# Kernel optimization log

Measured on AMD Instinct MI355X. Metric: run time of the kernel, lower is better.

Reference implementation:

```python
"""Hybrid bidirectional encoder trunk: DEPTH post-norm DeepNorm layers.

Token-mixing sub-layer: one combined input projection whose output columns are
partitioned into three parallel head groups that all read the same input:
  * Hyena order-2 gated long convolution (512 channels, 8 groups x 64): centred
    width-3 short conv on (v, x1, x2), bidirectional implicit filters of length
    SEQ from a Sin-FFN over sinusoidal position features times an exponential
    decay window, applied by FFT with zero padding to 2L;
  * differential attention (4 heads, q/k halves of dim 64, values of dim 128,
    rotary theta=10000 on the full q/k head dim, learned lambda, per-head RMS
    sub-norm, swept over 128-query blocks);
  * memory cross-attention (4 heads of dim 128) into 256 memory tokens.
Group outputs are concatenated (1536) and mapped by one output projection:
  x <- LayerNorm(alpha * x + mix(x)).
Channel sub-layer: gated MLP with a centred width-3 depthwise conv between the
up-projection and the SiLU gate:  x <- LayerNorm(alpha * x + ffn(x)).

Inputs: x (BATCH, SEQ, D_MODEL), mem (BATCH, 256, D_MODEL), per-layer weights
stacked on a leading DEPTH axis.  Output: (BATCH, SEQ, D_MODEL).
"""
import math
import jax
import jax.numpy as jnp
from jax import lax

D_MODEL = 1024
BATCH = 16
SEQ = 2048
DEPTH = 1

MEM_TOKENS = 256
HYENA_WIDTH = 512
HYENA_ORDER = 2
FILTER_EMB = 33
FILTER_HIDDEN = 64
FILTER_OUT_SCALE = 0.1
HYENA_TARGET = 1e-2
HYENA_FAST_DECAY_PCT = 0.3
HYENA_SLOW_DECAY_PCT = 1.5
HYENA_MIN_DECAY = math.log(HYENA_TARGET) / HYENA_FAST_DECAY_PCT
HYENA_MAX_DECAY = math.log(HYENA_TARGET) / HYENA_SLOW_DECAY_PCT
DIFF_HEADS = 4
DIFF_HEAD_DIM = 64
DIFF_WIDTH = DIFF_HEADS * 2 * DIFF_HEAD_DIM
MEM_HEADS = 4
MEM_HEAD_DIM = 128
MEM_WIDTH = MEM_HEADS * MEM_HEAD_DIM
MIX_WIDTH = HYENA_WIDTH + DIFF_WIDTH + MEM_WIDTH
IN_WIDTH = 3 * HYENA_WIDTH + 3 * DIFF_WIDTH + MEM_WIDTH
D_FF = 2816
SHORT_CONV = 3
ROPE_THETA = 10000.0
Q_BLOCK = 128
LN_EPS = 1e-5
RMS_EPS = 1e-5
DEEPNORM_ALPHA = (2.0 * DEPTH) ** 0.25
DEEPNORM_BETA = (8.0 * DEPTH) ** -0.25


def layer_norm(x, g, b):
    xf = x.astype(jnp.float32)
    mu = jnp.mean(xf, axis=-1, keepdims=True)
    xc = xf - mu
    var = jnp.mean(xc * xc, axis=-1, keepdims=True)
    return (xc * lax.rsqrt(var + LN_EPS) * g.astype(jnp.float32) + b.astype(jnp.float32)).astype(x.dtype)


def dwconv3(x, w, b):
    xp = jnp.pad(x, ((0, 0), (1, 1), (0, 0)))
    return xp[:, :-2] * w[0] + xp[:, 1:-1] * w[1] + xp[:, 2:] * w[2] + b


def rope_tables(seq_len, dim):
    inv_freq = ROPE_THETA ** (-jnp.arange(0, dim, 2, dtype=jnp.float32) / dim)
    ang = jnp.arange(seq_len, dtype=jnp.float32)[:, None] * inv_freq[None, :]
    ang = jnp.concatenate([ang, ang], axis=-1)
    return jnp.cos(ang), jnp.sin(ang)


def apply_rope(t, cos, sin):
    half = t.shape[-1] // 2
    tf = t.astype(jnp.float32)
    rot = jnp.concatenate([-tf[..., half:], tf[..., :half]], axis=-1)
    return (tf * cos + rot * sin).astype(t.dtype)


def hyena_filter_spectrum(seq_len, w1, b1, freq, w2, b2, w3):
    '''rfft of the bidirectional implicit filters laid out on 2L points: (L+1, ORDER, C).'''
    f32 = jnp.float32
    t = jnp.linspace(0.0, 1.0, seq_len, dtype=f32)[:, None]
    bands = (FILTER_EMB - 1) // 2
    fr = jnp.linspace(1e-4, bands - 1, bands, dtype=f32)[None, :]
    w = 2.0 * math.pi * jnp.arange(seq_len, dtype=f32)[:, None] / seq_len
    z = jnp.concatenate([t, jnp.cos(fr * w), -jnp.sin(fr * w)], axis=-1)
    freq = freq.astype(f32)
    h = jnp.sin(freq * (z @ w1.astype(f32) + b1.astype(f32)))
    h = jnp.sin(freq * (h @ w2.astype(f32) + b2.astype(f32)))
    h = h @ w3.astype(f32)
    deltas = jnp.abs(jnp.linspace(HYENA_MIN_DECAY, HYENA_MAX_DECAY, HYENA_WIDTH, dtype=f32))
    decay = jnp.exp(-t * deltas[None, :])
    h = h.reshape(seq_len, HYENA_ORDER, 2, HYENA_WIDTH) * decay[:, None, None, :]
    h_fwd, h_bwd = h[:, :, 0], h[:, :, 1]
    k = jnp.concatenate([h_fwd, jnp.zeros_like(h_fwd[:1]), h_bwd[:0:-1]], axis=0)
    return jnp.fft.rfft(k, axis=0)


def fft_long_conv(z, k_f, bias):
    L = z.shape[1]
    z_f = jnp.fft.rfft(z, n=2 * L, axis=1)
    y = jnp.fft.irfft(z_f * k_f[None], n=2 * L, axis=1)[:, :L]
    return y + z * bias


def hyena_mixer(u, conv_w, conv_b, k_f, bias):
    u = dwconv3(u, conv_w, conv_b).astype(jnp.float32)
    v, x1, x2 = jnp.split(u, 3, axis=-1)
    bias = bias.astype(jnp.float32)
    z = x1 * fft_long_conv(v, k_f[:, 0], bias[0])
    z = x2 * fft_long_conv(z, k_f[:, 1], bias[1])
    return z


def diff_attention(q, k, v, lam_params, subln_g, lambda_init):
    B, S = q.shape[0], q.shape[1]
    d = DIFF_HEAD_DIM
    cos, sin = rope_tables(S, d)
    q = apply_rope(jnp.transpose(q, (0, 2, 3, 1, 4)), cos, sin)
    k = apply_rope(jnp.transpose(k, (0, 2, 3, 1, 4)), cos, sin)
    v = jnp.transpose(v, (0, 2, 1, 3))
    lp = lam_params.astype(jnp.float32)
    lam = jnp.exp(jnp.sum(lp[0] * lp[1])) - jnp.exp(jnp.sum(lp[2] * lp[3])) + lambda_init
    scale = d ** -0.5
    n_blk = S // Q_BLOCK
    q_blocks = jnp.moveaxis(q.reshape(B, DIFF_HEADS, 2, n_blk, Q_BLOCK, d), 3, 0)

    def attend(q_blk):
        s = jnp.einsum('bhcqd,bhckd->bhcqk', q_blk, k).astype(jnp.float32) * scale
        p = jax.nn.softmax(s, axis=-1)
        a = p[:, :, 0] - lam * p[:, :, 1]
        return jnp.einsum('bhqk,bhke->bhqe', a.astype(v.dtype), v)

    o = lax.map(attend, q_blocks)
    o = jnp.moveaxis(o, 0, 2).reshape(B, DIFF_HEADS, S, 2 * d)
    of = o.astype(jnp.float32)
    of = of * lax.rsqrt(jnp.mean(of * of, axis=-1, keepdims=True) + RMS_EPS)
    of = of * subln_g.astype(jnp.float32) * (1.0 - lambda_init)
    return jnp.transpose(of, (0, 2, 1, 3)).reshape(B, S, DIFF_WIDTH).astype(v.dtype)


def memory_attention(q, mem, w_kv):
    B, S = q.shape[0], q.shape[1]
    M = mem.shape[1]
    q = q.reshape(B, S, MEM_HEADS, MEM_HEAD_DIM)
    kv = mem @ w_kv
    k, v = jnp.split(kv, 2, axis=-1)
    k = k.reshape(B, M, MEM_HEADS, MEM_HEAD_DIM)
    v = v.reshape(B, M, MEM_HEADS, MEM_HEAD_DIM)
    s = jnp.einsum('bshd,bmhd->bhsm', q, k).astype(jnp.float32) * (MEM_HEAD_DIM ** -0.5)
    p = jax.nn.softmax(s, axis=-1)
    o = jnp.einsum('bhsm,bmhd->bshd', p.astype(v.dtype), v)
    return o.reshape(B, S, MEM_WIDTH)


def setup_inputs(seed: int = 0) -> dict:
    key = jax.random.key(seed)
    ks = jax.random.split(key, 24)
    f32 = jnp.float32

    def nrm(k, shape, scale):
        return jax.random.normal(k, shape, f32) * scale

    L = DEPTH
    return {
        'x': nrm(ks[0], (BATCH, SEQ, D_MODEL), 1.0),
        'mem': nrm(ks[1], (BATCH, MEM_TOKENS, D_MODEL), 1.0),
        'w_in': nrm(ks[2], (L, D_MODEL, IN_WIDTH), D_MODEL ** -0.5),
        'hy_conv_w': nrm(ks[3], (L, SHORT_CONV, 3 * HYENA_WIDTH), SHORT_CONV ** -0.5),
        'hy_conv_b': nrm(ks[4], (L, 3 * HYENA_WIDTH), 0.02),
        'hy_w1': nrm(ks[5], (L, FILTER_EMB, FILTER_HIDDEN), FILTER_EMB ** -0.5),
        'hy_b1': nrm(ks[6], (L, FILTER_HIDDEN), 0.1),
        'hy_freq': 1.0 + nrm(ks[7], (L, FILTER_HIDDEN), 0.1),
        'hy_w2': nrm(ks[8], (L, FILTER_HIDDEN, FILTER_HIDDEN), FILTER_HIDDEN ** -0.5),
        'hy_b2': nrm(ks[9], (L, FILTER_HIDDEN), 0.1),
        'hy_w3': nrm(ks[10], (L, FILTER_HIDDEN, 2 * HYENA_ORDER * HYENA_WIDTH), FILTER_OUT_SCALE * FILTER_HIDDEN ** -0.5),
        'hy_bias': nrm(ks[11], (L, HYENA_ORDER, HYENA_WIDTH), 0.5),
        'diff_lambda': nrm(ks[12], (L, 4, DIFF_HEAD_DIM), 0.1),
        'diff_subln_g': 1.0 + nrm(ks[13], (L, 2 * DIFF_HEAD_DIM), 0.02),
        'mem_w_kv': nrm(ks[14], (L, D_MODEL, 2 * MEM_WIDTH), D_MODEL ** -0.5),
        'w_out': nrm(ks[15], (L, MIX_WIDTH, D_MODEL), DEEPNORM_BETA * MIX_WIDTH ** -0.5),
        'ln1_g': 1.0 + nrm(ks[16], (L, D_MODEL), 0.02),
        'ln1_b': nrm(ks[17], (L, D_MODEL), 0.02),
        'ffn_w_up': nrm(ks[18], (L, D_MODEL, 2 * D_FF), D_MODEL ** -0.5),
        'ffn_conv_w': nrm(ks[19], (L, SHORT_CONV, 2 * D_FF), SHORT_CONV ** -0.5),
        'ffn_conv_b': nrm(ks[20], (L, 2 * D_FF), 0.02),
        'ffn_w_down': nrm(ks[21], (L, D_FF, D_MODEL), DEEPNORM_BETA * D_FF ** -0.5),
        'ln2_g': 1.0 + nrm(ks[22], (L, D_MODEL), 0.02),
        'ln2_b': nrm(ks[23], (L, D_MODEL), 0.02),
    }


def reference(x, mem, w_in, hy_conv_w, hy_conv_b, hy_w1, hy_b1, hy_freq, hy_w2, hy_b2, hy_w3,
              hy_bias, diff_lambda, diff_subln_g, mem_w_kv, w_out, ln1_g, ln1_b,
              ffn_w_up, ffn_conv_w, ffn_conv_b, ffn_w_down, ln2_g, ln2_b):
    B, S = x.shape[0], x.shape[1]
    s1 = 3 * HYENA_WIDTH
    s2 = s1 + DIFF_WIDTH
    s3 = s2 + DIFF_WIDTH
    s4 = s3 + DIFF_WIDTH
    for l in range(DEPTH):
        lambda_init = 0.8 - 0.6 * math.exp(-0.3 * l)
        proj = x @ w_in[l]
        hy_u, dq, dk, dv, mq = jnp.split(proj, [s1, s2, s3, s4], axis=-1)
        k_f = hyena_filter_spectrum(S, hy_w1[l], hy_b1[l], hy_freq[l], hy_w2[l], hy_b2[l], hy_w3[l])
        y_h = hyena_mixer(hy_u, hy_conv_w[l], hy_conv_b[l], k_f, hy_bias[l]).astype(x.dtype)
        y_d = diff_attention(dq.reshape(B, S, DIFF_HEADS, 2, DIFF_HEAD_DIM),
                             dk.reshape(B, S, DIFF_HEADS, 2, DIFF_HEAD_DIM),
                             dv.reshape(B, S, DIFF_HEADS, 2 * DIFF_HEAD_DIM),
                             diff_lambda[l], diff_subln_g[l], lambda_init)
        y_m = memory_attention(mq, mem, mem_w_kv[l])
        mix = jnp.concatenate([y_h, y_d, y_m], axis=-1) @ w_out[l]
        x = layer_norm(DEEPNORM_ALPHA * x + mix, ln1_g[l], ln1_b[l])
        h = dwconv3(x @ ffn_w_up[l], ffn_conv_w[l], ffn_conv_b[l])
        g, u = jnp.split(h, 2, axis=-1)
        y = (jax.nn.silu(g) * u) @ ffn_w_down[l]
        x = layer_norm(DEEPNORM_ALPHA * x + y, ln2_g[l], ln2_b[l])
    return x
```

## Files before the change

### kernel.hip

```cpp
#include <hip/hip_runtime.h>
#include <hip/hip_cooperative_groups.h>
#include <cstdio>
#include <cstdint>
namespace cg = cooperative_groups;
#define LAS __attribute__((address_space(3)))
namespace pg8 {
#define PG8_LAS __attribute__((address_space(3)))
typedef unsigned short bf16_t;
typedef short bf16x8 __attribute__((ext_vector_type(8)));
typedef float f32x4 __attribute__((ext_vector_type(4)));
typedef unsigned u32x4 __attribute__((ext_vector_type(4)));
constexpr int BM = 256, BK = 64, HALF = 128, HTB = HALF * BK * 2  , STAGE_BYTES = 8 * HTB, NXCD = 8, WGM = 8;

__host__ __device__ __forceinline__ int lds_byte(int r, int c) { const int st = (r >> 4) * 2 + (c >> 5), rr = r & 15, cc = c & 31, ob = rr * 64 + cc * 2; return st * 1024 + (ob ^ (((ob >> 9) & 1) << 5)); }
__host__ __device__ __forceinline__ void stage_rc(int b, int& R, int& C) { const int st = b / 1024, sb = b % 1024, swz = sb ^ (((sb >> 9) & 1) << 5); R = (st >> 1) * 16 + swz / 64; C = (st & 1) * 32 + (swz % 64) / 2; }
__host__ __device__ __forceinline__ int perm32(int rho) { const int n = rho >> 4, i = rho & 15; return 8 * (i >> 2) + 4 * n + (i & 3); }

struct Unit { int pm, pn; };
struct Gemm { const bf16_t* A; const bf16_t* Bt; int M, N, K; };

struct StaticOrder {
    int nM, nN, nwg, G, c;
    __host__ __device__ void init(int M, int N, int G_, int c_) { nM = M / BM; nN = N / BM; nwg = nM * nN; G = G_; c = c_; }
    __host__ __device__ bool next(int i, Unit& u) const {
// ... 105 lines not shown
#pragma unroll
                for (int m = 0; m < 4; ++m)
#pragma unroll
                    for (int n = 0; n < 2; ++n) acc[a][b][m][n] = (f32x4){0.f, 0.f, 0.f, 0.f};
        cur = nxt; cA = nA; cB = nB; ++ui;
        if constexpr (ALIGN_EPI) { if (wr == 1) PG8_BAR; }
    }
    PG8_WAIT_V(0);
    if constexpr (!ALIGN_EPI) { if (wr == 0) PG8_BAR; }
    PG8_BAR;
    if constexpr (Epi::AFTER_DRAIN) { E.fused(acc, cur, wr, wc, fr, fq, lds, wid, lane); S.done(cur); }
#undef PG8_SA
#undef PG8_SB
#undef PG8_STAGE
#undef PG8_LDA
#undef PG8_LDB
#undef PG8_MMA
#undef PG8_WAIT_V
#undef PG8_WAIT_L
#undef PG8_BAR
#undef PG8_SCHED
}
}

using pg8::bf16_t; using pg8::bf16x8; using pg8::f32x4; using pg8::u32x4;
typedef float f32x16 __attribute__((ext_vector_type(16)));
typedef unsigned u32x2 __attribute__((ext_vector_type(2)));
typedef short bf16x4 __attribute__((ext_vector_type(4)));

constexpr int NB = 16, SEQ = 2048, DM = 1024, NT = NB * SEQ, MEMT = 256, NMT = NB * MEMT, HW = 512, INW = 3584, DFF = 2816, MIXW = 1536;
constexpr float ALPHA = 1.189207115002721f;
constexpr float LN_EPS = 1e-5f, RMS_EPS = 1e-5f;
constexpr int NTHR = 512, NWAVE = 8;
constexpr int LDS_BYTES = 143360;

constexpr size_t MiB = 1048576;
constexpr size_t WS_WALL = 0;
constexpr size_t WS_WKV  = 7 * MiB;
constexpr size_t WS_WOUT = 9 * MiB;
constexpr size_t WS_WUP  = 12 * MiB;
constexpr size_t WS_WDN  = 23 * MiB;
constexpr size_t WS_ROPE = 29 * MiB;
constexpr size_t WS_STAT = 29 * MiB + 524288;
constexpr size_t WS_XB   = 30 * MiB;
constexpr size_t WS_X1B  = 30 * MiB;
constexpr size_t WS_HTD  = 94 * MiB;
constexpr size_t WS_MEMB = 110 * MiB;
constexpr size_t WS_QKM  = 118 * MiB;
constexpr size_t WS_HT   = 214 * MiB;
constexpr size_t WS_KMEM = 342 * MiB;
constexpr size_t WS_VMT  = 346 * MiB;
constexpr size_t WS_KF   = 350 * MiB;
constexpr size_t WS_MIX  = 382 * MiB;
constexpr size_t WS_HH   = 96 * MiB;
constexpr size_t WS_ACT  = 272 * MiB;
constexpr size_t WS_BAR  = 478 * MiB;
constexpr size_t WS_END  = 478 * MiB + 65536;

__device__ __forceinline__ unsigned pk2(float lo, float hi) { unsigned r; asm volatile("v_cvt_pk_bf16_f32 %0, %1, %2" : "=v"(r) : "v"(lo), "v"(hi)); return r; }
__device__ __forceinline__ float bf2f(bf16_t v) { return __uint_as_float((unsigned)v << 16); }
__device__ __forceinline__ float lo2f(unsigned v) { return __uint_as_float(v << 16); }
__device__ __forceinline__ float hi2f(unsigned v) { return __uint_as_float(v & 0xffff0000u); }
#define LDS_WAIT() asm volatile("s_waitcnt lgkmcnt(0)" ::: "memory")

#ifndef FFT_HOST
#define FFT_FN __device__ __forceinline__
#define FFT_SYNC() __syncthreads()
// ... 116 lines not shown
            for (int m = 0; m < 4; ++m) { const int row = row0 + ai * 128 + m * 16; bf16_t* rowp = O + (size_t)row * MIXW + col0;
#pragma unroll
                for (int bj = 0; bj < 2; ++bj) { f32x4 v0 = acc[ai][bj][m][0], v1 = acc[ai][bj][m][1];
                    if (rot) { const int pos = row & (SEQ - 1), i0 = ((col0 + bj * 128) & 63) >> 1;
                        const f32x4* rp = (const f32x4*)(rope + pos * 32 + i0); const f32x4 r0 = rp[0], r1 = rp[1];
                        f32x4 o0, o1;
                        o0[0] = v0[0] * r0[0] - v0[1] * r0[1]; o0[1] = v0[1] * r0[0] + v0[0] * r0[1];
                        o0[2] = v0[2] * r0[2] - v0[3] * r0[3]; o0[3] = v0[3] * r0[2] + v0[2] * r0[3];
                        o1[0] = v1[0] * r1[0] - v1[1] * r1[1]; o1[1] = v1[1] * r1[0] + v1[0] * r1[1];
                        o1[2] = v1[2] * r1[2] - v1[3] * r1[3]; o1[3] = v1[3] * r1[2] + v1[2] * r1[3];
                        v0 = o0; v1 = o1; }
                    u32x4 w; w.x = pk2(v0[0], v0[1]); w.y = pk2(v0[2], v0[3]); w.z = pk2(v1[0], v1[1]); w.w = pk2(v1[2], v1[3]);
                    *(u32x4*)(rowp + bj * 128) = w; } }
    }
};
struct EpiRes {
    static constexpr bool PERM = false, AFTER_DRAIN = false;
    const float* X; float* O;
    __device__ __forceinline__ void operator()(const f32x4 (&acc)[2][2][4][2], const pg8::Unit& u, int wr, int wc, int fr, int fq) const {
        const int row0 = u.pm * 256 + wr * 64 + fr, col0 = u.pn * 256 + wc * 32 + 4 * fq;
#pragma unroll
        for (int ai = 0; ai < 2; ++ai)
#pragma unroll
            for (int m = 0; m < 4; ++m) { const size_t ro = (size_t)(row0 + ai * 128 + m * 16) * DM;
#pragma unroll
                for (int bj = 0; bj < 2; ++bj)
#pragma unroll
                    for (int n = 0; n < 2; ++n) { const int c = col0 + bj * 128 + 16 * n;
                        const f32x4 xv = *(const f32x4*)(X + ro + c); *(f32x4*)(O + ro + c) = acc[ai][bj][m][n] + xv * ALPHA; } }
    }
};
struct EpiRes2 {
    static constexpr bool PERM = false, AFTER_DRAIN = false;
    float* O; const float2* stat; const float* g; const float* b;
    __device__ __forceinline__ void operator()(const f32x4 (&acc)[2][2][4][2], const pg8::Unit& u, int wr, int wc, int fr, int fq) const {
        const int row0 = u.pm * 256 + wr * 64 + fr, col0 = u.pn * 256 + wc * 32 + 4 * fq;
#pragma unroll
        for (int bj = 0; bj < 2; ++bj)
#pragma unroll
            for (int n = 0; n < 2; ++n) { const int c = col0 + bj * 128 + 16 * n;
                const f32x4 gv = *(const f32x4*)(g + c), bv = *(const f32x4*)(b + c);
#pragma unroll
                for (int ai = 0; ai < 2; ++ai)
#pragma unroll
                    for (int m = 0; m < 4; ++m) { const int row = row0 + ai * 128 + m * 16; const float2 st = stat[row];
                        float* p = O + (size_t)row * DM + c; const f32x4 r1 = *(const f32x4*)p;
                        const f32x4 x1 = (r1 - st.x) * st.y * gv + bv; *(f32x4*)p = acc[ai][bj][m][n] + x1 * ALPHA; } }
    }
};


struct FfnOrder : pg8::StaticOrder {
    __device__ __forceinline__ long a_off(const pg8::Unit& u, size_t) const { return ((long)u.pm * 254 - 1) * (long)(DM * 2); }
};
constexpr int FFN_MT = 130;
constexpr int XCH_OFF = 131072 + 1024;
__device__ __forceinline__ float dpp_ror1(float v)  { return __int_as_float(__builtin_amdgcn_update_dpp(0, __float_as_int(v), 0x121, 0xF, 0xF, false)); }
__device__ __forceinline__ float dpp_ror15(float v) { return __int_as_float(__builtin_amdgcn_update_dpp(0, __float_as_int(v), 0x12F, 0xF, 0xF, false)); }
struct EpiFfn {
    static constexpr bool PERM = true, AFTER_DRAIN = false;
    bf16_t* ACT; const float* cw; const float* cb; LAS unsigned char* lds;
    __device__ __forceinline__ void operator()(const f32x4 (&acc)[2][2][4][2], const pg8::Unit& u, int wr, int wc, int fr, int fq) const {
        LAS float* XC = (LAS float*)(lds + XCH_OFF);
        const int colw = wc * 32 + 8 * fq;
        if (fr == 0 || fr == 15) {
            const int edge = (fr == 15) ? 1 : 0, m = (fr == 15) ? 3 : 0;
#pragma unroll
            for (int ai = 0; ai < 2; ++ai)
#pragma unroll
                for (int bj = 0; bj < 2; ++bj)
#pragma unroll
                    for (int n = 0; n < 2; ++n) { const f32x4 v = (m == 0) ? acc[ai][bj][0][n] : acc[ai][bj][3][n];
                        *(LAS f32x4*)(XC + ((ai * 2 + wr) * 2 + edge) * 256 + bj * 128 + colw + 4 * n) = v; }
        }
        asm volatile("s_waitcnt lgkmcnt(0)" ::: "memory"); __builtin_amdgcn_s_barrier(); asm volatile("" ::: "memory");
        const int slot0 = wr * 64 + fr, row_base = u.pm * 254 - 1;
#pragma unroll
        for (int bj = 0; bj < 2; ++bj) {
            const int gc = (u.pn * 256 + bj * 128 + colw) >> 1;
            f32x4 wg[3], wu[3];
#pragma unroll
            for (int j = 0; j < 3; ++j) { wg[j] = *(const f32x4*)(cw + (size_t)j * (2 * DFF) + gc); wu[j] = *(const f32x4*)(cw + (size_t)j * (2 * DFF) + DFF + gc); }
            const f32x4 bg = *(const f32x4*)(cb + gc), bu = *(const f32x4*)(cb + DFF + gc);
#pragma unroll
            for (int ai = 0; ai < 2; ++ai) {
                const int gidx = ai * 2 + wr;
                f32x4 pe[2], ne[2];
#pragma unroll
                for (int n = 0; n < 2; ++n) {
                    pe[n] = (gidx > 0) ? *(const LAS f32x4*)(XC + (((gidx - 1) * 2) + 1) * 256 + bj * 128 + colw + 4 * n) : (f32x4){0.f, 0.f, 0.f, 0.f};
                    ne[n] = (gidx < 3) ? *(const LAS f32x4*)(XC + (((gidx + 1) * 2) + 0) * 256 + bj * 128 + colw + 4 * n) : (f32x4){0.f, 0.f, 0.f, 0.f}; }
#pragma unroll
                for (int m = 0; m < 4; ++m) {
                    const int slot = ai * 128 + slot0 + m * 16, row = row_base + slot, t = row & (SEQ - 1);
                    f32x4 hv[2];
#pragma unroll
                    for (int n = 0; n < 2; ++n) {
                        const f32x4 cur = acc[ai][bj][m][n], prv = acc[ai][bj][m == 0 ? 0 : m - 1][n], nxt = acc[ai][bj][m == 3 ? 3 : m + 1][n];
                        f32x4 up, dn;
#pragma unroll
                        for (int e = 0; e < 4; ++e) { up[e] = dpp_ror1(fr == 15 ? prv[e] : cur[e]); dn[e] = dpp_ror15(fr == 0 ? nxt[e] : cur[e]); }
                        if (m == 0 && fr == 0) up = pe[n];
                        if (m == 3 && fr == 15) dn = ne[n];
                        if (t == 0) up = (f32x4){0.f, 0.f, 0.f, 0.f};
                        if (t == SEQ - 1) dn = (f32x4){0.f, 0.f, 0.f, 0.f};
                        const f32x4 w0 = n ? wu[0] : wg[0], w1 = n ? wu[1] : wg[1], w2 = n ? wu[2] : wg[2], bb = n ? bu : bg;
                        hv[n] = w0 * up + w1 * cur + w2 * dn + bb; }
                    if (slot >= 1 && slot <= 254 && row < NT) {
                        float o[4];
#pragma unroll
                        for (int e = 0; e < 4; ++e) { const float g = hv[0][e]; o[e] = g / (1.0f + __expf(-g)) * hv[1][e]; }
                        u32x2 w; w.x = pk2(o[0], o[1]); w.y = pk2(o[2], o[3]);
                        *(u32x2*)(ACT + (size_t)row * DFF + gc) = w; }
                }
            }
        }
    }
};

__device__ __forceinline__ int win_row(int n) {
    if (n < 1536) return 1536 + n;
    if (n < 2560) { const int q = n - 1536, blk = q >> 6, d = q & 63; return blk * 64 + 2 * (d & 31) + (d >> 5); }
    if (n < 3072) return 512 + n;
    return n - 2048;
}
template <int MODE> __device__ __forceinline__ void p0_transpose_item(const float* W, int K, int N, bf16_t* WT, LAS float* scr, int item, int lane) {
    const int nblk = N / 32, kb = item / nblk, nb = item % nblk, k0 = 64 * kb, n0 = 32 * nb;
#pragma unroll 8
    for (int i = 0; i < 32; ++i) { const int kk = 2 * i + (lane >> 5); scr[kk * 33 + (lane & 31)] = W[(size_t)(k0 + kk) * N + n0 + (lane & 31)]; }
    LDS_WAIT(); asm volatile("" ::: "memory");
    const int c = lane & 7;
#pragma unroll
    for (int j = 0; j < 4; ++j) { const int n = (lane >> 3) + 8 * j; const LAS float* s = scr + (8 * c) * 33 + n;
        u32x4 o; o.x = pk2(s[0 * 33], s[1 * 33]); o.y = pk2(s[2 * 33], s[3 * 33]); o.z = pk2(s[4 * 33], s[5 * 33]); o.w = pk2(s[6 * 33], s[7 * 33]);
        const int nn = n0 + n; const int dr = (MODE == 1) ? win_row(nn) : (MODE == 2) ? ((nn < DFF) ? ((nn >> 2) * 8 + (nn & 3)) : (((nn - DFF) >> 2) * 8 + 4 + ((nn - DFF) & 3))) : nn;
        *(u32x4*)(WT + (size_t)dr * K + k0 + 8 * c) = o; }
    LDS_WAIT(); asm volatile("" ::: "memory");
}
__device__ __forceinline__ void cvt_rows(const float* src, bf16_t* dst, size_t n8, int gw, int ngw, int lane) {
    for (size_t i = (size_t)gw * 64 + lane; i < n8; i += (size_t)ngw * 64) {
        const f32x4 a = ((const f32x4*)src)[2 * i], b = ((const f32x4*)src)[2 * i + 1];
        u32x4 w; w.x = pk2(a[0], a[1]); w.y = pk2(a[2], a[3]); w.z = pk2(b[0], b[1]); w.w = pk2(b[2], b[3]);
        ((u32x4*)dst)[i] = w; }
}
__device__ __forceinline__ void p0_filter_item(const float* w1, const float* b1, const float* fq, const float* w2, const float* b2, const float* w3, float* HTD, int item, int lane) {
    const int t0 = 2 * (item >> 2), ih = item & 3; float h2v[2], tl[2];
    const float fql = fq[lane], b1l = b1[lane], b2l = b2[lane];
#pragma unroll
    for (int tt = 0; tt < 2; ++tt) { const int t = t0 + tt; tl[tt] = (float)t * (1.0f / 2047.0f);
        const float w = 6.283185307179586f * (float)t / 2048.0f;
        float zk = 0.f;
        if (lane == 0) zk = tl[tt];
        else if (lane <= 16) { const float fr = 1e-4f + (float)(lane - 1) * ((15.0f - 1e-4f) / 15.0f); zk = cosf(fr * w); }
        else if (lane <= 32) { const float fr = 1e-4f + (float)(lane - 17) * ((15.0f - 1e-4f) / 15.0f); zk = -sinf(fr * w); }
        float a = b1l;
#pragma unroll 11
        for (int k = 0; k < 33; ++k) a += __shfl(zk, k) * w1[k * 64 + lane];
        const float h1 = sinf(fql * a);
        float a2 = b2l;
#pragma unroll 16
        for (int k = 0; k < 64; ++k) a2 += __shfl(h1, k) * w2[k * 64 + lane];
        h2v[tt] = sinf(fql * a2); }
    const float dmin = -15.350567286626973f, dmax = -3.0701134573253946f;
    float acc0[8], acc1[8];
#pragma unroll
    for (int i = 0; i < 8; ++i) { acc0[i] = 0.f; acc1[i] = 0.f; }
#pragma unroll 8
    for (int j = 0; j < 64; ++j) { const float s0 = __shfl(h2v[0], j), s1 = __shfl(h2v[1], j); const float* wr = w3 + (size_t)j * 2048 + ih * 512 + lane;
#pragma unroll
        for (int i = 0; i < 8; ++i) { const float wv = wr[64 * i]; acc0[i] += s0 * wv; acc1[i] += s1 * wv; } }
#pragma unroll
    for (int i = 0; i < 8; ++i) { const int col = ih * 512 + 64 * i + lane, c = col & 511;
        const float delta = fabsf(dmin + (float)c * ((dmax - dmin) / 511.0f));
        float2 o; o.x = acc0[i] * expf(-tl[0] * delta); o.y = acc1[i] * expf(-tl[1] * delta);
        *(float2*)(HTD + (size_t)col * 2048 + t0) = o; }
}
// ... 179 lines not shown
        for (int et = 0; et < 4; ++et)
#pragma unroll
            for (int g = 0; g < 4; ++g) { u32x2 w; w.x = pk2(o[et][4 * g] * inv, o[et][4 * g + 1] * inv); w.y = pk2(o[et][4 * g + 2] * inv, o[et][4 * g + 3] * inv);
                *(u32x2*)(orow + et * 32 + 8 * g + 4 * h) = w; }
    } else {
        LAS float* XL = (LAS float*)lds;
        if (comp == 1) {
#pragma unroll
            for (int et = 0; et < 4; ++et)
#pragma unroll
                for (int i = 0; i < 16; ++i) XL[(qb * 64 + et * 16 + i) * 64 + lane] = o[et][i] * inv;
        }
        __syncthreads();
        if (comp == 0) {
            float ss = 0.f;
#pragma unroll
            for (int et = 0; et < 4; ++et)
#pragma unroll
                for (int i = 0; i < 16; ++i) { const float ov = o[et][i] * inv - lam * XL[(qb * 64 + et * 16 + i) * 64 + lane]; o[et][i] = ov; ss += ov * ov; }
            ss += __shfl_xor(ss, 32);
            const float rs = rsqrtf(ss * (1.0f / 128.0f) + RMS_EPS) * 0.8f;
            bf16_t* orow = Op + (size_t)(qb * 32 + r) * ldo;
#pragma unroll
            for (int et = 0; et < 4; ++et)
#pragma unroll
                for (int g = 0; g < 4; ++g) { const int e = et * 32 + 8 * g + 4 * h; const f32x4 gv = *(const f32x4*)(subg + e);
                    u32x2 w; w.x = pk2(o[et][4 * g] * rs * gv[0], o[et][4 * g + 1] * rs * gv[1]); w.y = pk2(o[et][4 * g + 2] * rs * gv[2], o[et][4 * g + 3] * rs * gv[3]);
                    *(u32x2*)(orow + e) = w; }
        }
        __syncthreads();
    }
}

template <bool TO_BF16> __device__ __forceinline__ void ln_rows(float* io, bf16_t* ob, float2* stat, const float* g, const float* b, int tid) {
    const int lane = tid & 63, gw = blockIdx.x * NWAVE + (tid >> 6), ngw = gridDim.x * NWAVE;
    f32x4 gv[4], bv[4];
#pragma unroll
    for (int j = 0; j < 4; ++j) { gv[j] = ((const f32x4*)g)[lane + 64 * j]; bv[j] = ((const f32x4*)b)[lane + 64 * j]; }
    for (int row = gw; row < NT; row += ngw) {
        f32x4* xr = (f32x4*)(io + (size_t)row * DM) + lane; f32x4 v[4]; float s = 0.f;
#pragma unroll
        for (int j = 0; j < 4; ++j) { v[j] = xr[64 * j]; s += (v[j][0] + v[j][1]) + (v[j][2] + v[j][3]); }
#pragma unroll
        for (int o = 1; o < 64; o <<= 1) s += __shfl_xor(s, o);
        const float mean = s * (1.0f / DM); float s2 = 0.f;
#pragma unroll
        for (int j = 0; j < 4; ++j) { v[j] = v[j] - mean; s2 += (v[j][0] * v[j][0] + v[j][1] * v[j][1]) + (v[j][2] * v[j][2] + v[j][3] * v[j][3]); }
#pragma unroll
        for (int o = 1; o < 64; o <<= 1) s2 += __shfl_xor(s2, o);
        const float rstd = rsqrtf(s2 * (1.0f / DM) + LN_EPS);
        if (TO_BF16) {
            u32x2* o8 = (u32x2*)(ob + (size_t)row * DM) + lane;
#pragma unroll
            for (int j = 0; j < 4; ++j) { const f32x4 y = v[j] * rstd * gv[j] + bv[j]; u32x2 w; w.x = pk2(y[0], y[1]); w.y = pk2(y[2], y[3]); o8[64 * j] = w; }
            if (lane == 0) { float2 st; st.x = mean; st.y = rstd; stat[row] = st; }
        } else {
#pragma unroll
            for (int j = 0; j < 4; ++j) xr[64 * j] = v[j] * rstd * gv[j] + bv[j];
        }
    }
}

__device__ __forceinline__ void convgate_half(const bf16_t* HH, bf16_t* ACT, const float* cw, const float* cb, int half, int tid) {
    constexpr int NG = DFF / 8; const int total = (NT / 2) * NG;
    for (int idx = blockIdx.x * NTHR + tid; idx < total; idx += gridDim.x * NTHR) {
        const int rl = idx / NG, cg8 = idx - rl * NG, n0 = cg8 * 8, t = rl & (SEQ - 1);
        const bf16_t* hp = HH + (size_t)rl * (2 * DFF);
        float gsum[8], usum[8];
#pragma unroll
        for (int e = 0; e < 8; ++e) { gsum[e] = cb[n0 + e]; usum[e] = cb[DFF + n0 + e]; }
#pragma unroll
        for (int j = 0; j < 3; ++j) { const int tt = t + j - 1; if (tt < 0 || tt >= SEQ) continue;
            const u32x4 gq = *(const u32x4*)(hp + (ptrdiff_t)(j - 1) * (2 * DFF) + n0), uq = *(const u32x4*)(hp + (ptrdiff_t)(j - 1) * (2 * DFF) + DFF + n0);
            const float* wg = cw + (size_t)j * (2 * DFF) + n0; const float* wu = wg + DFF;
            const f32x4 wg0 = *(const f32x4*)wg, wg1 = *(const f32x4*)(wg + 4), wu0 = *(const f32x4*)wu, wu1 = *(const f32x4*)(wu + 4);
            gsum[0] += wg0[0] * lo2f(gq.x); gsum[1] += wg0[1] * hi2f(gq.x); gsum[2] += wg0[2] * lo2f(gq.y); gsum[3] += wg0[3] * hi2f(gq.y);
            gsum[4] += wg1[0] * lo2f(gq.z); gsum[5] += wg1[1] * hi2f(gq.z); gsum[6] += wg1[2] * lo2f(gq.w); gsum[7] += wg1[3] * hi2f(gq.w);
            usum[0] += wu0[0] * lo2f(uq.x); usum[1] += wu0[1] * hi2f(uq.x); usum[2] += wu0[2] * lo2f(uq.y); usum[3] += wu0[3] * hi2f(uq.y);
            usum[4] += wu1[0] * lo2f(uq.z); usum[5] += wu1[1] * hi2f(uq.z); usum[6] += wu1[2] * lo2f(uq.w); usum[7] += wu1[3] * hi2f(uq.w); }
        float a[8];
#pragma unroll
        for (int e = 0; e < 8; ++e) a[e] = gsum[e] / (1.0f + __expf(-gsum[e])) * usum[e];
        u32x4 w; w.x = pk2(a[0], a[1]); w.y = pk2(a[2], a[3]); w.z = pk2(a[4], a[5]); w.w = pk2(a[6], a[7]);
        *(u32x4*)(ACT + (size_t)(half * (NT / 2) + rl) * DFF + n0) = w;
    }
}

#define XB_TMO      128
#define XB_XCNT(j)  (256  + 64 * (j))
#define XB_XSUB(j)  (1280 + 64 * (j))
#define XB_XGEN(j)  (2304 + 64 * (j))
// ... 35 lines not shown
__device__ __forceinline__ void xcd_barrier(const XcdBarrier& b) {
    asm volatile("s_waitcnt vmcnt(0)" ::: "memory");
    __syncthreads();
    if (threadIdx.x == 0) {
        unsigned* bar = b.bar;
        __builtin_amdgcn_s_waitcnt(0);
        unsigned nloc = b.st[0], nx = b.st[1];
        if (nloc == 0u) { xcd_barrier_complete(bar, b.x, nloc, nx); b.st[0] = nloc; b.st[1] = nx; }
        const unsigned old = xb_add(&bar[XB_XSUB(b.x)], 1u);
        const unsigned gen = old / nloc;
        if (old + 1u == (gen + 1u) * nloc) {
            __builtin_amdgcn_fence(__ATOMIC_RELEASE, "agent");
            asm volatile("s_waitcnt vmcnt(0)" ::: "memory");
            const unsigned og = xb_add(&bar[XB_TOP], 1u);
            const unsigned tg = og / nx;
            if (og + 1u == (tg + 1u) * nx) xb_add(&bar[XB_TOPGEN], 1u);
            else XB_SPIN(xb_ld(&bar[XB_TOPGEN]) == tg, bar);
            __builtin_amdgcn_fence(__ATOMIC_ACQUIRE, "agent");
            xb_add(&bar[XB_XGEN(b.x)], 1u);
            asm volatile("s_waitcnt vmcnt(0)" ::: "memory");
        } else {
            XB_SPIN(xb_ld(&bar[XB_XGEN(b.x)]) == gen, bar);
            __builtin_amdgcn_fence(__ATOMIC_ACQUIRE, "agent");
            asm volatile("s_waitcnt vmcnt(0)" ::: "memory");
        }
    }
    __syncthreads();
}

#ifndef PH_MASK
#define PH_MASK 0xFFFFFF
#endif
#define PH(k) ((PH_MASK >> (k)) & 1)
#ifndef REP_P0
#define REP_P0 1
#endif
#ifndef REP_G1
#define REP_G1 1
#endif
#ifndef REP_DIFF
#define REP_DIFF 1
#endif
#ifndef REP_HY
#define REP_HY 1
#endif
#ifndef REP_MEM
#define REP_MEM 1
#endif
#ifndef REP_G3
#define REP_G3 1
#endif
#ifndef REP_G4
#define REP_G4 1
#endif
#ifndef REP_LN1
#define REP_LN1 1
#endif
struct Args { const float* in[24]; float* out; unsigned char* ws; };
__global__ void __launch_bounds__(NTHR, 2) hybrid_fwd(Args a) {
    extern __shared__ __attribute__((aligned(16))) unsigned char smem[];
    LAS unsigned char* lds = (LAS unsigned char*)smem;
    cg::grid_group grid = cg::this_grid();
    volatile LAS unsigned* bst = (volatile LAS unsigned*)(lds + 131072 + 64);
    if (threadIdx.x < 2) bst[threadIdx.x] = 0u;
    __syncthreads();
    const XcdBarrier bar = xcd_barrier_post((unsigned*)(a.ws + WS_BAR), bst);
// ... 28 lines not shown

    { NEWPHASE(); const int xcd = cu & 7, j = cu >> 3;
      float lam;
      { const float* lp = a.in[12]; const int l6 = tid & 63; float s01 = lp[l6] * lp[64 + l6], s23 = lp[128 + l6] * lp[192 + l6];
#pragma unroll
        for (int o = 1; o < 64; o <<= 1) { s01 += __shfl_xor(s01, o); s23 += __shfl_xor(s23, o); }
        lam = expf(s01) - expf(s23) + 0.2f; }
      if (PH(4)) for (int i = 0; i < 4 * REP_DIFF; ++i) {
          const int bh = ((i & 3) * 8 + xcd) * 2 + (j >> 4), qblk = j & 15, b = bh >> 2, hd = bh & 3;
          const size_t tok0 = (size_t)b * SEQ;
          attn_unit<2>(lds, QKM + (tok0 + qblk * 128) * MIXW + hd * 128, MIXW, QKM + tok0 * MIXW + 512 + hd * 128, MIXW,
                       HT + (size_t)(1536 + hd * 128) * NT + tok0, NT, SEQ, 0.125f * 1.4426950408889634f,
                       MIX + (tok0 + qblk * 128) * MIXW + 512 + hd * 128, MIXW, lam, a.in[13], tid); }
      if (PH(5)) for (int i = 0; i < 2 * REP_MEM; ++i) {
          const int bh = ((i & 1) * 8 + xcd) * 4 + (j >> 3), qblk = j & 7, b = bh >> 2, hd = bh & 3;
          const size_t tok0 = (size_t)b * SEQ;
          attn_unit<1>(lds, QKM + (tok0 + qblk * 256) * MIXW + 1024 + hd * 128, MIXW, KMEM + (size_t)b * MEMT * 512 + hd * 128, 512,
                       VMT + (size_t)(hd * 128) * NMT + b * MEMT, NMT, MEMT, 0.08838834764831845f * 1.4426950408889634f,
                       MIX + (tok0 + qblk * 256) * MIXW + 1024 + hd * 128, MIXW, 0.f, nullptr, tid); }
      if (PH(6)) for (int i = 0; i < 2 * REP_HY; ++i) {
          const int cgp = ((i & 1) * 8 + xcd) * 4 + (j >> 3), bp = j & 7;
          hyena_item(HT, KF, a.in[3], a.in[4], a.in[11], MIX, lds, bp, cgp, tid); } }
    xcd_barrier(bar);

#ifdef REP_SYNC
    for (int rep = 0; rep < REP_SYNC; ++rep) xcd_barrier(bar);
#endif
    for (int rep = 0; rep < REP_G3; ++rep) if (PH(7)) { NEWPHASE(); pg8::Gemm g{MIX, (const bf16_t*)(ws + WS_WOUT), NT, DM, MIXW}; pg8::StaticOrder S; S.init(g.M, g.N, G, cu);
      EpiRes E{a.in[0], a.out};
      pg8::gemm_phase<EpiRes, pg8::StaticOrder, true, true>(lds, g, S, E); }
    xcd_barrier(bar);
    for (int rep = 0; rep < REP_LN1; ++rep) if (PH(8)) { NEWPHASE(); ln_rows<true>(a.out, X1B, STAT, a.in[16], a.in[17], tid); }
    xcd_barrier(bar);
    for (int rep = 0; rep < REP_G4; ++rep) if (PH(9)) { NEWPHASE(); pg8::Gemm g{X1B, (const bf16_t*)(ws + WS_WUP), FFN_MT * 256, 2 * DFF, DM}; FfnOrder S; S.init(g.M, g.N, G, cu);
      EpiFfn E{ACT, a.in[19], a.in[20], lds};
      pg8::gemm_phase<EpiFfn, FfnOrder, true, true>(lds, g, S, E); }
    xcd_barrier(bar);
    if (PH(11)) { NEWPHASE(); pg8::Gemm g{ACT, (const bf16_t*)(ws + WS_WDN), NT, DM, DFF}; pg8::StaticOrder S; S.init(g.M, g.N, G, cu);
      EpiRes2 E{a.out, STAT, a.in[16], a.in[17]};
      pg8::gemm_phase<EpiRes2, pg8::StaticOrder, true, true>(lds, g, S, E); }
    xcd_barrier(bar);
    if (PH(12)) { NEWPHASE(); ln_rows<false>(a.out, nullptr, nullptr, a.in[22], a.in[23], tid); }
}

extern "C" void kernel_launch(void* const* d_in, const int* in_sizes, int n_in, void* d_out, int out_size, void* d_ws, size_t ws_size, hipStream_t stream) {
    static int grid = 0;
    if (grid == 0) {
        if (n_in != 24 || out_size != NT * DM || ws_size < WS_END) { fprintf(stderr, "kernel_launch: unexpected shapes (n_in %d, out %d, ws %zu)\n", n_in, out_size, ws_size); grid = -1; return; }
        int dev = 0, cus = 0, per_cu = 0;
        hipGetDevice(&dev); hipDeviceGetAttribute(&cus, hipDeviceAttributeMultiprocessorCount, dev);
        if (hipFuncSetAttribute((const void*)hybrid_fwd, hipFuncAttributeMaxDynamicSharedMemorySize, LDS_BYTES) != hipSuccess) { fprintf(stderr, "kernel_launch: hipFuncSetAttribute failed\n"); grid = -1; return; }
        if (hipOccupancyMaxActiveBlocksPerMultiprocessor(&per_cu, (const void*)hybrid_fwd, NTHR, LDS_BYTES) != hipSuccess || per_cu < 1) { fprintf(stderr, "kernel_launch: occupancy query says %d\n", per_cu); per_cu = 1; }
        (void)hipGetLastError();
        grid = cus * per_cu;
        fprintf(stderr, "kernel_launch: grid %d (cus %d x %d)\n", grid, cus, per_cu);
    }
    if (grid < 0) return;
    if (hipMemsetAsync((char*)d_ws + WS_BAR, 0, XCD_BAR_WORDS * 4, stream) != hipSuccess) { fprintf(stderr, "kernel_launch: memset failed\n"); return; }
    Args a{};
    for (int i = 0; i < 24; ++i) a.in[i] = (const float*)d_in[i];
    a.out = (float*)d_out; a.ws = (unsigned char*)d_ws;
    void* args[] = {&a};
    const hipError_t e = hipLaunchCooperativeKernel((const void*)hybrid_fwd, dim3(grid), dim3(NTHR), args, LDS_BYTES, stream);
    if (e != hipSuccess) fprintf(stderr, "kernel_launch: cooperative launch failed: %s (grid %d)\n", hipGetErrorString(e), grid);
}
```

Before: 1.743 ms.

## Prefetch FFN conv weights into LDS, unroll LN and convert loops, use fast rcp

The FFN up-projection order now issues an asynchronous global-to-LDS load of the depthwise conv weights and biases for each tile, double-buffered. The epilogue reads these from LDS instead of global memory. The layer-norm and fp32-to-bf16 conversion loops are unrolled two and four ways to keep more loads in flight, and the SiLU division becomes a hardware reciprocal. LDS allocation grows, and the diff adds optional profiling hooks (reverse order, repeated phases) that are off by default.

After: 1.707 ms. 2.1% less time.

```diff
diff --git a/kernel.hip b/kernel.hip
--- a/kernel.hip
+++ b/kernel.hip
@@ -161,7 +161,7 @@
 constexpr float ALPHA = 1.189207115002721f;
 constexpr float LN_EPS = 1e-5f, RMS_EPS = 1e-5f;
 constexpr int NTHR = 512, NWAVE = 8;
-constexpr int LDS_BYTES = 143360;
+constexpr int LDS_BYTES = 151552;
 
 constexpr size_t MiB = 1048576;
 constexpr size_t WS_WALL = 0;
@@ -344,7 +344,7 @@
 };
 struct EpiRes2 {
     static constexpr bool PERM = false, AFTER_DRAIN = false;
-    float* O; const float2* stat; const float* g; const float* b;
+    const float* R; float* O; const float2* stat; const float* g; const float* b;
     __device__ __forceinline__ void operator()(const f32x4 (&acc)[2][2][4][2], const pg8::Unit& u, int wr, int wc, int fr, int fq) const {
         const int row0 = u.pm * 256 + wr * 64 + fr, col0 = u.pn * 256 + wc * 32 + 4 * fq;
 #pragma unroll
@@ -356,14 +356,25 @@
                 for (int ai = 0; ai < 2; ++ai)
 #pragma unroll
                     for (int m = 0; m < 4; ++m) { const int row = row0 + ai * 128 + m * 16; const float2 st = stat[row];
-                        float* p = O + (size_t)row * DM + c; const f32x4 r1 = *(const f32x4*)p;
-                        const f32x4 x1 = (r1 - st.x) * st.y * gv + bv; *(f32x4*)p = acc[ai][bj][m][n] + x1 * ALPHA; } }
+                        const size_t off = (size_t)row * DM + c; const f32x4 r1 = *(const f32x4*)(R + off);
+                        const f32x4 x1 = (r1 - st.x) * st.y * gv + bv; *(f32x4*)(O + off) = acc[ai][bj][m][n] + x1 * ALPHA; } }
     }
 };
 
 
+struct RevOrder : pg8::StaticOrder {
+    __device__ __forceinline__ bool next(int i, pg8::Unit& u) const { const int rounds = (nwg + G - 1) / G; if (i >= rounds) return false; return pg8::StaticOrder::next(rounds - 1 - i, u); }
+};
+constexpr int CWL_OFF = 131072 + 1024 + 8192;
 struct FfnOrder : pg8::StaticOrder {
+    const float* cw; const float* cb; LAS unsigned char* lds; mutable int cnt;
     __device__ __forceinline__ long a_off(const pg8::Unit& u, size_t) const { return ((long)u.pm * 254 - 1) * (long)(DM * 2); }
+    __device__ __forceinline__ void a_ready(const pg8::Unit& u) const {
+        const int tid = threadIdx.x, w = __builtin_amdgcn_readfirstlane(tid >> 6), lane = tid & 63, buf = cnt & 1; ++cnt;
+        const float* src = (w < 3) ? cw + (size_t)w * (2 * DFF) : (w < 6) ? cw + (size_t)(w - 3) * (2 * DFF) + DFF : (w == 6) ? cb : cb + DFF;
+        src += u.pn * 128 + lane * 4;
+        if (lane < 32) __builtin_amdgcn_global_load_lds((const unsigned*)src, (LAS unsigned*)(lds + CWL_OFF + buf * 4096 + w * 512), 16, 0, 0);
+    }
 };
 constexpr int FFN_MT = 130;
 constexpr int XCH_OFF = 131072 + 1024;
@@ -371,9 +382,10 @@
 __device__ __forceinline__ float dpp_ror15(float v) { return __int_as_float(__builtin_amdgcn_update_dpp(0, __float_as_int(v), 0x12F, 0xF, 0xF, false)); }
 struct EpiFfn {
     static constexpr bool PERM = true, AFTER_DRAIN = false;
-    bf16_t* ACT; const float* cw; const float* cb; LAS unsigned char* lds;
+    bf16_t* ACT; LAS unsigned char* lds; mutable int ecnt;
     __device__ __forceinline__ void operator()(const f32x4 (&acc)[2][2][4][2], const pg8::Unit& u, int wr, int wc, int fr, int fq) const {
         LAS float* XC = (LAS float*)(lds + XCH_OFF);
+        const LAS float* WL = (const LAS float*)(lds + CWL_OFF + (ecnt & 1) * 4096); ++ecnt;
         const int colw = wc * 32 + 8 * fq;
         if (fr == 0 || fr == 15) {
             const int edge = (fr == 15) ? 1 : 0, m = (fr == 15) ? 3 : 0;
@@ -390,10 +402,11 @@
 #pragma unroll
         for (int bj = 0; bj < 2; ++bj) {
             const int gc = (u.pn * 256 + bj * 128 + colw) >> 1;
+            const LAS float* wl = WL + ((bj * 128 + colw) >> 1);
             f32x4 wg[3], wu[3];
 #pragma unroll
-            for (int j = 0; j < 3; ++j) { wg[j] = *(const f32x4*)(cw + (size_t)j * (2 * DFF) + gc); wu[j] = *(const f32x4*)(cw + (size_t)j * (2 * DFF) + DFF + gc); }
-            const f32x4 bg = *(const f32x4*)(cb + gc), bu = *(const f32x4*)(cb + DFF + gc);
+            for (int j = 0; j < 3; ++j) { wg[j] = *(const LAS f32x4*)(wl + j * 128); wu[j] = *(const LAS f32x4*)(wl + (3 + j) * 128); }
+            const f32x4 bg = *(const LAS f32x4*)(wl + 6 * 128), bu = *(const LAS f32x4*)(wl + 7 * 128);
 #pragma unroll
             for (int ai = 0; ai < 2; ++ai) {
                 const int gidx = ai * 2 + wr;
@@ -421,7 +434,7 @@
                     if (slot >= 1 && slot <= 254 && row < NT) {
                         float o[4];
 #pragma unroll
-                        for (int e = 0; e < 4; ++e) { const float g = hv[0][e]; o[e] = g / (1.0f + __expf(-g)) * hv[1][e]; }
+                        for (int e = 0; e < 4; ++e) { const float g = hv[0][e]; o[e] = g * __builtin_amdgcn_rcpf(1.0f + __expf(-g)) * hv[1][e]; }
                         u32x2 w; w.x = pk2(o[0], o[1]); w.y = pk2(o[2], o[3]);
                         *(u32x2*)(ACT + (size_t)row * DFF + gc) = w; }
                 }
@@ -450,10 +463,16 @@
     LDS_WAIT(); asm volatile("" ::: "memory");
 }
 __device__ __forceinline__ void cvt_rows(const float* src, bf16_t* dst, size_t n8, int gw, int ngw, int lane) {
-    for (size_t i = (size_t)gw * 64 + lane; i < n8; i += (size_t)ngw * 64) {
-        const f32x4 a = ((const f32x4*)src)[2 * i], b = ((const f32x4*)src)[2 * i + 1];
-        u32x4 w; w.x = pk2(a[0], a[1]); w.y = pk2(a[2], a[3]); w.z = pk2(b[0], b[1]); w.w = pk2(b[2], b[3]);
-        ((u32x4*)dst)[i] = w; }
+    const size_t stride = (size_t)ngw * 64;
+    for (size_t i = (size_t)gw * 64 + lane; i < n8; i += 4 * stride) {
+        f32x4 a[4], c[4];
+#pragma unroll
+        for (int u = 0; u < 4; ++u) { const size_t k = i + u * stride; if (k < n8) { a[u] = ((const f32x4*)src)[2 * k]; c[u] = ((const f32x4*)src)[2 * k + 1]; } }
+#pragma unroll
+        for (int u = 0; u < 4; ++u) { const size_t k = i + u * stride; if (k < n8) {
+            u32x4 w; w.x = pk2(a[u][0], a[u][1]); w.y = pk2(a[u][2], a[u][3]); w.z = pk2(c[u][0], c[u][1]); w.w = pk2(c[u][2], c[u][3]);
+            ((u32x4*)dst)[k] = w; } }
+    }
 }
 __device__ __forceinline__ void p0_filter_item(const float* w1, const float* b1, const float* fq, const float* w2, const float* b2, const float* w3, float* HTD, int item, int lane) {
     const int t0 = 2 * (item >> 2), ih = item & 3; float h2v[2], tl[2];
@@ -699,31 +718,40 @@
     }
 }
 
-template <bool TO_BF16> __device__ __forceinline__ void ln_rows(float* io, bf16_t* ob, float2* stat, const float* g, const float* b, int tid) {
+template <bool TO_BF16> __device__ __forceinline__ void ln_rows(float* io, bf16_t* ob, float2* stat, const float* g, const float* b, int tid, float* alt = nullptr) {
     const int lane = tid & 63, gw = blockIdx.x * NWAVE + (tid >> 6), ngw = gridDim.x * NWAVE;
     f32x4 gv[4], bv[4];
 #pragma unroll
     for (int j = 0; j < 4; ++j) { gv[j] = ((const f32x4*)g)[lane + 64 * j]; bv[j] = ((const f32x4*)b)[lane + 64 * j]; }
-    for (int row = gw; row < NT; row += ngw) {
-        f32x4* xr = (f32x4*)(io + (size_t)row * DM) + lane; f32x4 v[4]; float s = 0.f;
-#pragma unroll
-        for (int j = 0; j < 4; ++j) { v[j] = xr[64 * j]; s += (v[j][0] + v[j][1]) + (v[j][2] + v[j][3]); }
-#pragma unroll
-        for (int o = 1; o < 64; o <<= 1) s += __shfl_xor(s, o);
-        const float mean = s * (1.0f / DM); float s2 = 0.f;
-#pragma unroll
-        for (int j = 0; j < 4; ++j) { v[j] = v[j] - mean; s2 += (v[j][0] * v[j][0] + v[j][1] * v[j][1]) + (v[j][2] * v[j][2] + v[j][3] * v[j][3]); }
-#pragma unroll
-        for (int o = 1; o < 64; o <<= 1) s2 += __shfl_xor(s2, o);
-        const float rstd = rsqrtf(s2 * (1.0f / DM) + LN_EPS);
-        if (TO_BF16) {
-            u32x2* o8 = (u32x2*)(ob + (size_t)row * DM) + lane;
-#pragma unroll
-            for (int j = 0; j < 4; ++j) { const f32x4 y = v[j] * rstd * gv[j] + bv[j]; u32x2 w; w.x = pk2(y[0], y[1]); w.y = pk2(y[2], y[3]); o8[64 * j] = w; }
-            if (lane == 0) { float2 st; st.x = mean; st.y = rstd; stat[row] = st; }
-        } else {
-#pragma unroll
-            for (int j = 0; j < 4; ++j) xr[64 * j] = v[j] * rstd * gv[j] + bv[j];
+    for (int row0 = gw; row0 < NT; row0 += 2 * ngw) {
+        f32x4 v[2][4];
+#pragma unroll
+        for (int u = 0; u < 2; ++u) { const int row = row0 + u * ngw; if (row < NT) { const f32x4* xr = (const f32x4*)(io + (size_t)row * DM) + lane;
+#pragma unroll
+            for (int j = 0; j < 4; ++j) v[u][j] = xr[64 * j]; } }
+#pragma unroll
+        for (int u = 0; u < 2; ++u) { const int row = row0 + u * ngw; if (row >= NT) continue;
+            float s = 0.f;
+#pragma unroll
+            for (int j = 0; j < 4; ++j) s += (v[u][j][0] + v[u][j][1]) + (v[u][j][2] + v[u][j][3]);
+#pragma unroll
+            for (int o = 1; o < 64; o <<= 1) s += __shfl_xor(s, o);
+            const float mean = s * (1.0f / DM); float s2 = 0.f;
+#pragma unroll
+            for (int j = 0; j < 4; ++j) { v[u][j] = v[u][j] - mean; s2 += (v[u][j][0] * v[u][j][0] + v[u][j][1] * v[u][j][1]) + (v[u][j][2] * v[u][j][2] + v[u][j][3] * v[u][j][3]); }
+#pragma unroll
+            for (int o = 1; o < 64; o <<= 1) s2 += __shfl_xor(s2, o);
+            const float rstd = rsqrtf(s2 * (1.0f / DM) + LN_EPS);
+            if (TO_BF16) {
+                u32x2* o8 = (u32x2*)(ob + (size_t)row * DM) + lane;
+#pragma unroll
+                for (int j = 0; j < 4; ++j) { const f32x4 y = v[u][j] * rstd * gv[j] + bv[j]; u32x2 w; w.x = pk2(y[0], y[1]); w.y = pk2(y[2], y[3]); o8[64 * j] = w; }
+                if (lane == 0) { float2 st; st.x = mean; st.y = rstd; stat[row] = st; }
+            } else {
+                f32x4* wr_ = (alt ? (f32x4*)(alt + (size_t)row * DM) : (f32x4*)(io + (size_t)row * DM)) + lane;
+#pragma unroll
+                for (int j = 0; j < 4; ++j) wr_[64 * j] = v[u][j] * rstd * gv[j] + bv[j];
+            }
         }
     }
 }
@@ -825,6 +853,9 @@
 #define PH_MASK 0xFFFFFF
 #endif
 #define PH(k) ((PH_MASK >> (k)) & 1)
+#ifndef G5ORDER
+#define G5ORDER pg8::StaticOrder
+#endif
 #ifndef REP_P0
 #define REP_P0 1
 #endif
@@ -919,14 +950,20 @@
     xcd_barrier(bar);
     for (int rep = 0; rep < REP_LN1; ++rep) if (PH(8)) { NEWPHASE(); ln_rows<true>(a.out, X1B, STAT, a.in[16], a.in[17], tid); }
     xcd_barrier(bar);
-    for (int rep = 0; rep < REP_G4; ++rep) if (PH(9)) { NEWPHASE(); pg8::Gemm g{X1B, (const bf16_t*)(ws + WS_WUP), FFN_MT * 256, 2 * DFF, DM}; FfnOrder S; S.init(g.M, g.N, G, cu);
-      EpiFfn E{ACT, a.in[19], a.in[20], lds};
+    for (int rep = 0; rep < REP_G4; ++rep) if (PH(9)) { NEWPHASE(); pg8::Gemm g{X1B, (const bf16_t*)(ws + WS_WUP), FFN_MT * 256, 2 * DFF, DM}; FfnOrder S; S.init(g.M, g.N, G, cu); S.cw = a.in[19]; S.cb = a.in[20]; S.lds = lds; S.cnt = 0;
+      EpiFfn E{ACT, lds, 0};
       pg8::gemm_phase<EpiFfn, FfnOrder, true, true>(lds, g, S, E); }
     xcd_barrier(bar);
-    if (PH(11)) { NEWPHASE(); pg8::Gemm g{ACT, (const bf16_t*)(ws + WS_WDN), NT, DM, DFF}; pg8::StaticOrder S; S.init(g.M, g.N, G, cu);
-      EpiRes2 E{a.out, STAT, a.in[16], a.in[17]};
-      pg8::gemm_phase<EpiRes2, pg8::StaticOrder, true, true>(lds, g, S, E); }
+    if (PH(11)) { NEWPHASE(); pg8::Gemm g{ACT, (const bf16_t*)(ws + WS_WDN), NT, DM, DFF}; G5ORDER S; S.init(g.M, g.N, G, cu);
+      EpiRes2 E{a.out, a.out, STAT, a.in[16], a.in[17]};
+#ifdef REP_G5
+      { EpiRes2 E2{a.out, (float*)(ws + WS_HH), STAT, a.in[16], a.in[17]}; pg8::gemm_phase<EpiRes2, G5ORDER, true, true>(lds, g, S, E2); xcd_barrier(bar); }
+#endif
+      pg8::gemm_phase<EpiRes2, G5ORDER, true, true>(lds, g, S, E); }
     xcd_barrier(bar);
+#ifdef REP_LN2
+    { NEWPHASE(); ln_rows<false>(a.out, nullptr, nullptr, a.in[22], a.in[23], tid, (float*)(ws + WS_HH)); xcd_barrier(bar); }
+#endif
     if (PH(12)) { NEWPHASE(); ln_rows<false>(a.out, nullptr, nullptr, a.in[22], a.in[23], tid); }
 }
 
```
